# Optimization experiments

Measured on AMD Instinct MI355X. Metric: run time of the kernel, lower is better.

## Reference

```python
"""One layer of a bidirectional hybrid encoder trunk with Hymba-style parallel head groups.

Inputs : x (BATCH, SEQ, D_MODEL) f32, c (BATCH, D_MODEL) f32 conditioning vector,
         positions (BATCH, SEQ) int32, plus per-layer weights stacked over DEPTH.
Output : (BATCH, SEQ, D_MODEL).

Layer l:
  mod = silu(c) @ W_ada + b -> (shift1, scale1, gate1, shift2, scale2, gate2)
  h   = RMSNorm(x) * (1 + scale1) + shift1
  P   = h @ W_in   (one combined projection, columns partitioned among head groups)
    MLA group  : [c_q | c_kv | k_rope]  -> low-rank up-projections, QK-norm, rotary, dense bidirectional softmax
    mLSTM group: [q | k | v | o | gates] -> centred depthwise conv on q,k, forward + backward chunkwise mLSTM scans
  x   = x + gate1 * (concat(MLA heads, mLSTM heads) @ W_out)
  h2  = RMSNorm(x) * (1 + scale2) + shift2
  x   = x + gate2 * (relu(h2 @ W1)^2 @ W2)
"""
import jax, jax.numpy as jnp
from jax import lax
import numpy as np

D_MODEL = 2048
BATCH = 1
SEQ = 8192
DEPTH = 1

N_MLA_HEADS = D_MODEL // 256
MLA_NOPE_DIM = 128
ROPE_DIM = 64
MLA_QK_DIM = MLA_NOPE_DIM + ROPE_DIM
MLA_V_DIM = 128
Q_LORA = D_MODEL // 4
KV_LORA = D_MODEL // 8
ROPE_THETA = 10000.0
Q_BLOCK = 128
MLA_WIDTH = N_MLA_HEADS * MLA_V_DIM

N_MLSTM_HEADS = 4
MLSTM_HEAD_DIM = D_MODEL // 8
MLSTM_WIDTH = N_MLSTM_HEADS * MLSTM_HEAD_DIM
MLSTM_CHUNK = 128
CONV_WIDTH = 5
N_GATE_COLS = 4 * N_MLSTM_HEADS

D_MIX = MLA_WIDTH + MLSTM_WIDTH
D_FF = 4 * D_MODEL
IN_SIZES = (Q_LORA, KV_LORA, ROPE_DIM, MLSTM_WIDTH, MLSTM_WIDTH, MLSTM_WIDTH, MLSTM_WIDTH, N_GATE_COLS)
D_IN = sum(IN_SIZES)
IN_SPLIT_POINTS = tuple(int(v) for v in np.cumsum(IN_SIZES)[:-1])
EPS = 1e-6
M_INIT = -1e30


def rmsnorm(x, g):
    xf = x.astype(jnp.float32)
    y = xf * lax.rsqrt(jnp.mean(xf * xf, axis=-1, keepdims=True) + EPS)
    return (y * g.astype(jnp.float32)).astype(x.dtype)


def modulate(h, shift, scale):
    return h * (1 + scale) + shift


def rope(xp, positions):
    half = ROPE_DIM // 2
    freqs = ROPE_THETA ** (-jnp.arange(half, dtype=jnp.float32) / half)
    ang = positions.astype(jnp.float32)[..., None] * freqs
    cos = jnp.cos(ang)[:, :, None, :]
    sin = jnp.sin(ang)[:, :, None, :]
    x1 = xp[..., :half].astype(jnp.float32)
    x2 = xp[..., half:].astype(jnp.float32)
    out = jnp.concatenate([x1 * cos - x2 * sin, x1 * sin + x2 * cos], axis=-1)
    return out.astype(xp.dtype)


def dense_attention_blocks(q, k, v):
    B, S, H, Dq = q.shape
    nb = S // Q_BLOCK
    qb = q.reshape(B, nb, Q_BLOCK, H, Dq).transpose(1, 0, 2, 3, 4)
    scale = Dq ** -0.5

    def one_block(qi):
        s = jnp.einsum('bqhd,bkhd->bhqk', qi, k).astype(jnp.float32) * scale
        p = jax.nn.softmax(s, axis=-1).astype(v.dtype)
        return jnp.einsum('bhqk,bkhd->bqhd', p, v)

    o = lax.map(one_block, qb)
    return o.transpose(1, 0, 2, 3, 4).reshape(B, S, H * v.shape[-1])


def mlstm_chunkwise(q, k, v, log_i, log_f):
    """Stabilised chunkwise-parallel mLSTM (one direction).
    q, k, v: (B, H, S, d) f32 (k already scaled by d^-0.5); log_i, log_f: (B, H, S) f32.
    C_t = f_t C_{t-1} + i_t v_t k_t^T, n_t = f_t n_{t-1} + i_t k_t,
    h_t = C_t q_t / max(|n_t . q_t|, 1), carried in log-stabilised form with running max m.
    """
    B, H, S, d = q.shape
    L = MLSTM_CHUNK
    nc = S // L
    chunk = lambda t: t.reshape(B, H, nc, L, *t.shape[3:]).swapaxes(0, 2).swapaxes(1, 2)
    qc, kc, vc = chunk(q), chunk(k), chunk(v)
    ic, fc = chunk(log_i), chunk(log_f)
    tril = jnp.tril(jnp.ones((L, L), dtype=bool))

    def step(carry, inp):
        C, n, m = carry
        qt, kt, vt, it, ft = inp
        b = jnp.cumsum(ft, axis=-1)
        log_inter = b + m[..., None]
        logD = jnp.where(tril, b[..., :, None] - b[..., None, :] + it[..., None, :], -jnp.inf)
        m_t = jnp.maximum(log_inter, jnp.max(logD, axis=-1))
        Dm = jnp.exp(logD - m_t[..., None])
        w_inter = jnp.exp(log_inter - m_t)
        scores = jnp.einsum('bhtd,bhsd->bhts', qt, kt) * Dm
        num = jnp.einsum('bhts,bhsd->bhtd', scores, vt) \
            + w_inter[..., None] * jnp.einsum('bhvk,bhtk->bhtv', C, qt)
        den = jnp.sum(scores, axis=-1) + w_inter * jnp.einsum('bhtk,bhk->bht', qt, n)
        h = num / jnp.maximum(jnp.abs(den), jnp.exp(-m_t))[..., None]
        bL = b[..., -1]
        log_w = bL[..., None] - b + it
        m_new = jnp.maximum(bL + m, jnp.max(log_w, axis=-1))
        decay = jnp.exp(bL + m - m_new)
        w = jnp.exp(log_w - m_new[..., None])
        C_new = decay[..., None, None] * C + jnp.einsum('bhs,bhsv,bhsk->bhvk', w, vt, kt)
        n_new = decay[..., None] * n + jnp.einsum('bhs,bhsk->bhk', w, kt)
        return (C_new, n_new, m_new), h

    init = (jnp.zeros((B, H, d, d), jnp.float32),
            jnp.zeros((B, H, d), jnp.float32),
            jnp.full((B, H), M_INIT, jnp.float32))
    _, hs = lax.scan(step, init, (qc, kc, vc, ic, fc))
    return hs.transpose(1, 2, 0, 3, 4).reshape(B, H, S, d)


def setup_inputs(seed: int = 0) -> dict:
    key = jax.random.key(seed)
    ks = jax.random.split(key, 24)
    f32 = jnp.float32
    nrm = lambda k, shape, fan_in, s=1.0: jax.random.normal(k, shape, f32) * (s * fan_in ** -0.5)
    gain = lambda k, shape: 1.0 + 0.05 * jax.random.normal(k, shape, f32)
    gate_base = jnp.concatenate([jnp.zeros((N_MLSTM_HEADS,), f32), jnp.linspace(3.0, 6.0, N_MLSTM_HEADS, dtype=f32),
                                 jnp.zeros((N_MLSTM_HEADS,), f32), jnp.linspace(3.0, 6.0, N_MLSTM_HEADS, dtype=f32)])
    return {
        "x": jax.random.normal(ks[0], (BATCH, SEQ, D_MODEL), f32),
        "c": jax.random.normal(ks[1], (BATCH, D_MODEL), f32),
        "positions": jnp.broadcast_to(jnp.arange(SEQ, dtype=jnp.int32), (BATCH, SEQ)),
        "w_ada": nrm(ks[2], (DEPTH, D_MODEL, 6 * D_MODEL), D_MODEL, 0.5),
        "b_ada": 0.02 * jax.random.normal(ks[3], (DEPTH, 6 * D_MODEL), f32),
        "norm_mix_g": gain(ks[4], (DEPTH, D_MODEL)),
        "w_in": nrm(ks[5], (DEPTH, D_MODEL, D_IN), D_MODEL),
        "b_gates": gate_base + 0.1 * jax.random.normal(ks[6], (DEPTH, N_GATE_COLS), f32),
        "conv_w": nrm(ks[7], (DEPTH, CONV_WIDTH, 2 * MLSTM_WIDTH), CONV_WIDTH),
        "conv_b": 0.02 * jax.random.normal(ks[8], (DEPTH, 2 * MLSTM_WIDTH), f32),
        "q_lora_g": gain(ks[9], (DEPTH, Q_LORA)),
        "w_uq": nrm(ks[10], (DEPTH, Q_LORA, N_MLA_HEADS * MLA_QK_DIM), Q_LORA),
        "kv_lora_g": gain(ks[11], (DEPTH, KV_LORA)),
        "w_ukv": nrm(ks[12], (DEPTH, KV_LORA, N_MLA_HEADS * (MLA_NOPE_DIM + MLA_V_DIM)), KV_LORA),
        "q_norm_g": gain(ks[13], (DEPTH, MLA_QK_DIM)),
        "k_norm_g": gain(ks[14], (DEPTH, MLA_QK_DIM)),
        "mlstm_norm_g": gain(ks[15], (DEPTH, N_MLSTM_HEADS, MLSTM_HEAD_DIM)),
        "w_out": nrm(ks[16], (DEPTH, D_MIX, D_MODEL), D_MIX),
        "norm_mlp_g": gain(ks[17], (DEPTH, D_MODEL)),
        "w_ff1": nrm(ks[18], (DEPTH, D_MODEL, D_FF), D_MODEL),
        "w_ff2": nrm(ks[19], (DEPTH, D_FF, D_MODEL), D_FF),
    }


def reference(x, c, positions, w_ada, b_ada, norm_mix_g, w_in, b_gates, conv_w, conv_b,
              q_lora_g, w_uq, kv_lora_g, w_ukv, q_norm_g, k_norm_g, mlstm_norm_g,
              w_out, norm_mlp_g, w_ff1, w_ff2):
    B, S, D = x.shape
    H, HM, DM = N_MLA_HEADS, N_MLSTM_HEADS, MLSTM_HEAD_DIM
    for l in range(DEPTH):
        mod = jax.nn.silu(c) @ w_ada[l] + b_ada[l]
        shift1, scale1, gate1, shift2, scale2, gate2 = jnp.split(mod[:, None, :], 6, axis=-1)

        h = modulate(rmsnorm(x, norm_mix_g[l]), shift1, scale1)
        proj = h @ w_in[l]
        c_q, c_kv, k_pe, q_m, k_m, v_m, o_m, g_m = jnp.split(proj, IN_SPLIT_POINTS, axis=-1)

        q = (rmsnorm(c_q, q_lora_g[l]) @ w_uq[l]).reshape(B, S, H, MLA_QK_DIM)
        kv = (rmsnorm(c_kv, kv_lora_g[l]) @ w_ukv[l]).reshape(B, S, H, MLA_NOPE_DIM + MLA_V_DIM)
        k_nope, v = kv[..., :MLA_NOPE_DIM], kv[..., MLA_NOPE_DIM:]
        k_full = jnp.concatenate([k_nope, jnp.broadcast_to(k_pe[:, :, None, :], (B, S, H, ROPE_DIM))], axis=-1)
        q = rmsnorm(q, q_norm_g[l])
        k_full = rmsnorm(k_full, k_norm_g[l])
        q = jnp.concatenate([q[..., :MLA_NOPE_DIM], rope(q[..., MLA_NOPE_DIM:], positions)], axis=-1)
        k_full = jnp.concatenate([k_full[..., :MLA_NOPE_DIM], rope(k_full[..., MLA_NOPE_DIM:], positions)], axis=-1)
        attn_out = dense_attention_blocks(q, k_full, v)

        qk = jnp.concatenate([q_m, k_m], axis=-1)
        qk = lax.conv_general_dilated(qk, conv_w[l][:, None, :].astype(qk.dtype), window_strides=(1,),
                                      padding='SAME', dimension_numbers=('NWC', 'WIO', 'NWC'),
                                      feature_group_count=2 * MLSTM_WIDTH)
        qk = jax.nn.silu(qk + conv_b[l])
        to_heads = lambda t: t.reshape(B, S, HM, DM).transpose(0, 2, 1, 3).astype(jnp.float32)
        qh = to_heads(qk[..., :MLSTM_WIDTH])
        kh = to_heads(qk[..., MLSTM_WIDTH:]) * (DM ** -0.5)
        vh = to_heads(v_m)
        gates = (g_m.astype(jnp.float32) + b_gates[l].astype(jnp.float32)).reshape(B, S, 4, HM)
        gates = gates.transpose(2, 0, 3, 1)
        i_fwd, f_fwd, i_bwd, f_bwd = gates[0], gates[1], gates[2], gates[3]
        h_fwd = mlstm_chunkwise(qh, kh, vh, i_fwd, jax.nn.log_sigmoid(f_fwd))
        flip = lambda t: jnp.flip(t, axis=2)
        h_bwd = flip(mlstm_chunkwise(flip(qh), flip(kh), flip(vh), flip(i_bwd), flip(jax.nn.log_sigmoid(f_bwd))))
        hm = (h_fwd + h_bwd).transpose(0, 2, 1, 3)
        hm = rmsnorm(hm, mlstm_norm_g[l]).astype(x.dtype)
        mlstm_out = (jax.nn.sigmoid(o_m).reshape(B, S, HM, DM) * hm).reshape(B, S, MLSTM_WIDTH)

        mixed = jnp.concatenate([attn_out.astype(x.dtype), mlstm_out], axis=-1) @ w_out[l]
        x = x + gate1 * mixed

        h2 = modulate(rmsnorm(x, norm_mlp_g[l]), shift2, scale2)
        y = jnp.square(jax.nn.relu(h2 @ w_ff1[l])) @ w_ff2[l]
        x = x + gate2 * y
    return x
```

## Files before the change

kernel.hip:

```cpp
#include <hip/hip_runtime.h>
#include <hip/hip_cooperative_groups.h>
#include <cstdio>
#include <cstdint>
namespace cg = cooperative_groups;

#ifndef MK_MULTI
#define MK_MULTI 0
#endif

#define LAS __attribute__((address_space(3)))
typedef unsigned short bf16_t;
typedef short bf16x8 __attribute__((ext_vector_type(8)));
typedef short s16x4 __attribute__((ext_vector_type(4)));
typedef float f32x4 __attribute__((ext_vector_type(4)));
typedef float f32x2 __attribute__((ext_vector_type(2)));
typedef float f32x16 __attribute__((ext_vector_type(16)));
typedef unsigned u32x4 __attribute__((ext_vector_type(4)));
typedef unsigned u32x2 __attribute__((ext_vector_type(2)));

constexpr int SEQ = 8192, DM = 2048, DIN = 4944, DINP = 5120, DFF = 8192;
constexpr int NH = 8, DQK = 192, DV = 128, QLORA = 512, KVLORA = 256;
constexpr int HM = 4, DH = 256, LCH = 128, NCH = 64;
constexpr int OFF_CQ = 0, OFF_CKV = 512, OFF_KPE = 768, OFF_QM = 832, OFF_KM = 1856, OFF_VM = 2880, OFF_OM = 3904, OFF_GM = 4928;
constexpr float EPS = 1e-6f;
// ... 11 lines not shown
constexpr size_t WS_AC = 856064;
constexpr size_t WS_WIN = 2 * MiB, WS_WUQ = 22 * MiB, WS_WUKV = 24 * MiB, WS_WOUT = 26 * MiB;
constexpr size_t WS_CST = 34 * MiB;
constexpr size_t WS_W1 = 34 * MiB, WS_W2 = 66 * MiB;
constexpr size_t WS_H = 98 * MiB;
constexpr size_t WS_Q = 98 * MiB;
constexpr size_t WS_MIX = 130 * MiB;
constexpr size_t WS_PROJ = 162 * MiB;
constexpr size_t WS_CQN = 242 * MiB, WS_CKVN = 250 * MiB;
constexpr size_t WS_GATES = 254 * MiB;
constexpr size_t WS_NST = 255 * MiB;
constexpr size_t WS_ACT = 130 * MiB;
constexpr size_t WS_KV = 258 * MiB;
constexpr size_t WS_K = 290 * MiB;
constexpr size_t WS_QH = 314 * MiB, WS_KH = 330 * MiB, WS_KT = 346 * MiB, WS_VT = 362 * MiB;
constexpr size_t WS_END = 378 * MiB;

struct Params {
    const float* x; const float* c; const int* pos; const float* w_ada; const float* b_ada; const float* norm_mix_g; const float* w_in;
    const float* b_gates; const float* conv_w; const float* conv_b; const float* q_lora_g; const float* w_uq; const float* kv_lora_g;
    const float* w_ukv; const float* q_norm_g; const float* k_norm_g; const float* mlstm_norm_g; const float* w_out; const float* norm_mlp_g;
    const float* w_ff1; const float* w_ff2;
    float* out; unsigned char* ws; int ph_lo, ph_hi;
};

#define LAUNDER_V(x) asm volatile("" : "+v"(x))
#define LAUNDER_S(x) asm volatile("" : "+s"(x))
__device__ __forceinline__ int tid_opaque() { int t = threadIdx.x; LAUNDER_V(t); return t; }
__device__ __forceinline__ unsigned cvt_pk_bf16(float lo, float hi) { unsigned r; asm volatile("v_cvt_pk_bf16_f32 %0, %1, %2" : "=v"(r) : "v"(lo), "v"(hi)); return r; }
__device__ __forceinline__ float bf_lo(unsigned w) { return __uint_as_float(w << 16); }
__device__ __forceinline__ float bf_hi(unsigned w) { return __uint_as_float(w & 0xffff0000u); }
// ... 323 lines not shown
    bf16_t* Ow = Ob + (long)(wid * QBLK) * LDO;
#pragma unroll
    for (int r = 0; r < 16; ++r) { const int orow = crow(r, hi);
#pragma unroll
        for (int d0 = 0; d0 < 4; ++d0) Ow[(long)orow * LDO + d0 * 32 + r32] = f2bf(o[d0][r] * rli[r]); }
    __syncthreads();
#undef SLOAD
#undef SWRITE
#undef SWAIT
#undef RESC
}
#undef SBAR
}

template <class RowMap>
__device__ __forceinline__ void transpose_item(const float* __restrict__ W, int K, int N, bf16_t* __restrict__ WT, float* scr, int kb, int nb, int lane, RowMap rm) {
    const int k0 = 64 * kb, n0 = 32 * nb; const int nn = n0 + (lane & 31); const bool ok = nn < N;
#pragma unroll 8
    for (int i = 0; i < 32; ++i) { const int kk = 2 * i + (lane >> 5); scr[kk * 33 + (lane & 31)] = ok ? W[(size_t)(k0 + kk) * N + nn] : 0.f; }
    asm volatile("s_waitcnt lgkmcnt(0)" ::: "memory");
    const int c = lane & 7;
#pragma unroll
    for (int j = 0; j < 4; ++j) { const int nl = (lane >> 3) + 8 * j; const int n = n0 + nl; const float* s = scr + (8 * c) * 33 + nl;
        u32x4 o; o.x = cvt_pk_bf16(s[0 * 33], s[1 * 33]); o.y = cvt_pk_bf16(s[2 * 33], s[3 * 33]); o.z = cvt_pk_bf16(s[4 * 33], s[5 * 33]); o.w = cvt_pk_bf16(s[6 * 33], s[7 * 33]);
        if (n < N) *(u32x4*)(WT + (size_t)rm(n) * K + k0 + 8 * c) = o; }
    asm volatile("s_waitcnt lgkmcnt(0)" ::: "memory");
}
struct RowId { __device__ __forceinline__ int operator()(int n) const { return n; } };
struct RowUq { __device__ __forceinline__ int operator()(int n) const { return (n / DQK) * 256 + (n % DQK); } };

__device__ __forceinline__ void phase0(const Params& P, char* lds, int G) {
    const int tid = tid_opaque(), lane = tid & 63, wave = tid >> 6;
    const int gw = blockIdx.x * NWAVES + wave, NGW = G * NWAVES;
    float* modp = (float*)(P.ws + WS_MODP);
    for (int task = gw; task < 768; task += NGW) {
        const int ks = task / 48, cb = task % 48;
        const float s0 = silu_f(P.c[ks * 128 + lane]), s1 = silu_f(P.c[ks * 128 + 64 + lane]);
        f32x4 acc = {0.f, 0.f, 0.f, 0.f};
        const float* wp = P.w_ada + (size_t)(ks * 128) * (6 * DM) + cb * 256 + lane * 4;
#pragma unroll 8
        for (int kk = 0; kk < 128; ++kk) { const float sv = __shfl(kk < 64 ? s0 : s1, kk & 63); const f32x4 w = *(const f32x4*)(wp + (size_t)kk * (6 * DM)); acc += w * sv; }
        *(f32x4*)(modp + (size_t)ks * (6 * DM) + cb * 256 + lane * 4) = acc;
    }
    float* scr = (float*)(lds + wave * 16384);
    constexpr int I_IN = 32 * 155, I_UQ = 8 * 48, I_UKV = 4 * 64, I_OUT = 32 * 64, NIT = I_IN + I_UQ + I_UKV + I_OUT;
    for (int it = gw; it < NIT; it += NGW) {
        int r = it;
        if (r < I_IN) { transpose_item(P.w_in, DM, DIN, (bf16_t*)(P.ws + WS_WIN), scr, r / 155, r % 155, lane, RowId()); continue; } r -= I_IN;
        if (r < I_UQ) { transpose_item(P.w_uq, QLORA, NH * DQK, (bf16_t*)(P.ws + WS_WUQ), scr, r / 48, r % 48, lane, RowUq()); continue; } r -= I_UQ;
        if (r < I_UKV) { transpose_item(P.w_ukv, KVLORA, NH * 256, (bf16_t*)(P.ws + WS_WUKV), scr, r / 64, r % 64, lane, RowId()); continue; } r -= I_UKV;
        transpose_item(P.w_out, DM, DM, (bf16_t*)(P.ws + WS_WOUT), scr, r / 64, r % 64, lane, RowId());
    }
}
__device__ __forceinline__ void norm_mod_rows(const float* __restrict__ src, const float* __restrict__ g, const float* sh, const float* sc, bf16_t* __restrict__ dst, int G) {
    const int tid = tid_opaque(), lane = tid & 63, wave = tid >> 6;
    const int gw = blockIdx.x * NWAVES + wave, NGW = G * NWAVES;
    for (int row = gw; row < SEQ; row += NGW) {
        const f32x4* xr = (const f32x4*)(src + (size_t)row * DM) + lane;
        f32x4 v[8]; float ss = 0.f;
#pragma unroll
        for (int j = 0; j < 8; ++j) { v[j] = xr[64 * j]; ss += (v[j].x * v[j].x + v[j].y * v[j].y) + (v[j].z * v[j].z + v[j].w * v[j].w); }
        const float rstd = rsqrtf(wave_sum(ss) * (1.f / DM) + EPS);
        u32x2* o8 = (u32x2*)(dst + (size_t)row * DM) + lane;
#pragma unroll
        for (int j = 0; j < 8; ++j) { const int col = lane * 4 + 256 * j; const f32x4 gg = *(const f32x4*)(g + col); const f32x4 s1 = *(const f32x4*)(sc + col), s0 = *(const f32x4*)(sh + col);
            f32x4 y = v[j] * rstd * gg; y = y * (s1 + 1.f) + s0;
// ... 13 lines not shown
        for (int ks = 0; ks < 16; ++ks) a += modp[(size_t)ks * (6 * DM) + n];
        mod[n] = a; }
    __syncthreads();
    norm_mod_rows(P.x, P.norm_mix_g, sh, sc, (bf16_t*)(P.ws + WS_H), G);
    __syncthreads();
}
__device__ __forceinline__ void phase6b(const Params& P, char* lds, int G) {
    const int tid = tid_opaque(), lane = tid & 63, wave = tid >> 6;
    const int gw = blockIdx.x * NWAVES + wave, NGW = G * NWAVES;
    const float* mod = (const float*)(P.ws + WS_MOD);
    float* sh = (float*)lds; float* sc = sh + DM;
    for (int n = tid; n < 2 * DM; n += NTHREADS) sh[n] = mod[3 * DM + n];
    __syncthreads();
    norm_mod_rows(P.out, P.norm_mlp_g, sh, sc, (bf16_t*)(P.ws + WS_H), G);
    __syncthreads();
    float* scr = (float*)(lds + wave * 16384);
    constexpr int I_1 = 32 * 256, I_2 = 128 * 64;
    for (int it = gw; it < I_1 + I_2; it += NGW) {
        if (it < I_1) transpose_item(P.w_ff1, DM, DFF, (bf16_t*)(P.ws + WS_W1), scr, it / 256, it % 256, lane, RowId());
        else { const int r = it - I_1; transpose_item(P.w_ff2, DFF, DM, (bf16_t*)(P.ws + WS_W2), scr, r / 64, r % 64, lane, RowId()); }
    }
}

__device__ __forceinline__ void phase2(const Params& P, char* lds, int G) {
    const int tid = tid_opaque(), lane = tid & 63, wave = tid >> 6;
    const int gw = blockIdx.x * NWAVES + wave, NGW = G * NWAVES;
    const bf16_t* proj = (const bf16_t*)(P.ws + WS_PROJ);
    { bf16_t* cqn = (bf16_t*)(P.ws + WS_CQN); bf16_t* ckvn = (bf16_t*)(P.ws + WS_CKVN);
      float gq[8], gk[8];
#pragma unroll
      for (int e = 0; e < 8; ++e) { gq[e] = P.q_lora_g[lane * 8 + e]; gk[e] = P.kv_lora_g[(lane & 31) * 8 + e]; }
      for (int row = gw; row < SEQ; row += NGW) {
        const u32x4 wq = *(const u32x4*)(proj + (size_t)row * DINP + OFF_CQ + lane * 8);
        const u32x4 wk = *(const u32x4*)(proj + (size_t)row * DINP + OFF_CKV + (lane & 31) * 8);
        float fq[8], fk[8]; unpack8(wq, fq); unpack8(wk, fk);
// ... 76 lines not shown
        const float d0 = i0 - b0, d1 = i1 - b1;
        float pmx = fmaxf(d0, d1);
#pragma unroll
        for (int o = 1; o < 64; o <<= 1) { const float t = __shfl_up(pmx, o); if (lane >= o) pmx = fmaxf(pmx, t); }
        float prev = __shfl_up(pmx, 1); if (lane == 0) prev = -INFINITY;
        const float pm0 = fmaxf(prev, d0), pm1 = pmx;
        const float bL = __shfl(b1, 63), pmL = __shfl(pmx, 63);
        const size_t base = (size_t)(dir * HM + h) * SEQ;
        BC[base + t0] = b0; BC[base + t1] = b1; IG[base + t0] = i0; IG[base + t1] = i1;
        PM[base + t0] = b0 + pm0; PM[base + t1] = b1 + pm1;
        WL[base + t0] = bL - b0 + i0; WL[base + t1] = bL - b1 + i1;
        if (lane == 63) { BL[(dir * HM + h) * NCH + c] = bL; AC[(dir * HM + h) * NCH + c] = bL + pmL; }
      } }
}

__device__ __forceinline__ void m2_block(const Params& P, char* lds, int blk) {
    const int tid = tid_opaque(), lane = tid & 63, wid = tid >> 6, r = lane & 15, g = lane >> 4;
    const int dir = blk >> 7, h = (blk >> 5) & 3, vs = (blk >> 2) & 7, ksl = blk & 3;
    const int vi = wid >> 2, ki = wid & 3, v0 = 32 * vs + 16 * vi, k0 = 64 * ksl + 16 * ki;
    const int dh = dir * HM + h;
    const float* BL = (const float*)(P.ws + WS_BL) + dh * NCH; const float* AC = (const float*)(P.ws + WS_AC) + dh * NCH;
    const float* WL = (const float*)(P.ws + WS_WL) + (size_t)dh * SEQ;
    const bf16_t* KT = (const bf16_t*)(P.ws + WS_KT); const bf16_t* VT = (const bf16_t*)(P.ws + WS_VT);
    bf16_t* CST = (bf16_t*)(P.ws + WS_CST); float* NST = (float*)(P.ws + WS_NST);
    float* s_mA = (float*)lds; float* s_dec = s_mA + NCH;
    if (tid == 0) { float m = -1e30f;
#pragma unroll 1
        for (int st = 0; st < NCH; ++st) { const int c = dir ? NCH - 1 - st : st; const float bL = BL[c], a = AC[c]; const float mn = fmaxf(bL + m, a);
            s_dec[c] = __expf(bL + m - mn); s_mA[c] = mn; m = mn; } }
    __syncthreads();
    const bool do_n = (vs == 0 && vi == 0);
    f32x4 acc = {0.f, 0.f, 0.f, 0.f}; float nacc = 0.f;
    for (int st = 0; st < NCH; ++st) {
        const int c = dir ? NCH - 1 - st : st;
        const size_t hc = (size_t)h * NCH + c;
        u32x4 av[4], bv[4]; f32x4 wl[4][2];
#pragma unroll
        for (int ks = 0; ks < 4; ++ks) { const int s0 = 32 * ks + 8 * g;
            av[ks] = *(const u32x4*)(VT + (hc * DH + v0 + r) * LCH + s0); bv[ks] = *(const u32x4*)(KT + (hc * DH + k0 + r) * LCH + s0);
            wl[ks][0] = *(const f32x4*)(WL + LCH * c + s0); wl[ks][1] = *(const f32x4*)(WL + LCH * c + s0 + 4); }
        { bf16_t* cp = CST + ((size_t)dh * NCH + c) * (DH * DH) + (size_t)(v0 + 4 * g) * DH + k0 + r;
#pragma unroll
          for (int i = 0; i < 4; ++i) cp[(size_t)i * DH] = f2bf(acc[i]);
          if (do_n && g == 0) NST[((size_t)dh * NCH + c) * DH + k0 + r] = nacc; }
        const float dec = s_dec[c], mA = s_mA[c];
        acc = acc * dec; nacc *= dec;
        float nsum = 0.f;
#pragma unroll
        for (int ks = 0; ks < 4; ++ks) {
            float w[8], a[8], b[8];
#pragma unroll
            for (int j = 0; j < 4; ++j) { w[j] = __expf(wl[ks][0][j] - mA); w[4 + j] = __expf(wl[ks][1][j] - mA); }
            unpack8(av[ks], a); unpack8(bv[ks], b);
#pragma unroll
            for (int j = 0; j < 8; ++j) { a[j] *= w[j]; nsum += w[j] * b[j]; }
            const u32x4 aw = pack8(a);
            acc = __builtin_amdgcn_mfma_f32_16x16x32_bf16(*(const bf16x8*)&aw, *(const bf16x8*)&bv[ks], acc, 0, 0, 0);
        }
        nsum += __shfl_xor(nsum, 16); nsum += __shfl_xor(nsum, 32);
        nacc += nsum;
    }
    __syncthreads();
}

constexpr int M3_LV = 1024, M3_LVS = 272, M3_LC = M3_LV + 256 * M3_LVS, M3_LCS = 528;
static_assert(M3_LC + 128 * M3_LCS <= LDS_BYTES, "M3 LDS");
__device__ __forceinline__ void m3_unit(const Params& P, char* lds, int h, int c) {
    const int tid = tid_opaque(), lane = tid & 63, wid = __builtin_amdgcn_readfirstlane(tid >> 6), r = lane & 15, g = lane >> 4;
    const int T0 = LCH * c, tl = 16 * wid + r;
    const char* QHc = (const char*)(P.ws + WS_QH) + ((size_t)h * SEQ + T0 + 16 * wid) * (DH * 2);
    const char* KHc = (const char*)(P.ws + WS_KH) + ((size_t)h * SEQ + T0) * (DH * 2);
    const char* VTc = (const char*)(P.ws + WS_VT) + ((size_t)h * NCH + c) * (DH * LCH * 2);
    const unsigned o512 = (unsigned)(r * 512 + g * 16);
    float* s_mb = (float*)lds; char* LV = lds + M3_LV; char* LC = lds + M3_LC;
    { u32x4 v[8];
#pragma unroll
// ... 99 lines not shown
    char* mx0 = (char*)(P.ws + WS_MIX) + ((size_t)(T0 + 16 * wid) * DM + 1024 + h * DH) * 2;
    const char* gmp = (const char*)(P.mlstm_norm_g + h * DH);
    const unsigned opr = (unsigned)(4 * g * DINP * 2 + r * 2), omx = (unsigned)(4 * g * DM * 2 + r * 2);
#pragma unroll
    for (int vt = 0; vt < 16; ++vt) { const float gm = ldgu<float>(gmp + 64 * vt, (unsigned)r * 4u);
#pragma unroll
        for (int i = 0; i < 4; ++i) { const float om = bf2f(ldgu<bf16_t>(pr0 + i * (DINP * 2) + 32 * vt, opr));
            *(bf16_t*)(mx0 + i * (DM * 2) + 32 * vt + omx) = f2bf(acc[vt][i] * ss[i] * gm * sigmoid_f(om)); }
        if ((vt & 3) == 3) asm volatile("" ::: "memory"); }
    __syncthreads();
}

__device__ __forceinline__ void phase4(const Params& P, int G) {
    const int tid = tid_opaque(), lane = tid & 63, wave = tid >> 6;
    const int gw = blockIdx.x * NWAVES + wave, NGW = G * NWAVES;
    bf16_t* Q = (bf16_t*)(P.ws + WS_Q); bf16_t* K = (bf16_t*)(P.ws + WS_K); const bf16_t* KRAW = (const bf16_t*)(P.ws + WS_KV); const bf16_t* proj = (const bf16_t*)(P.ws + WS_PROJ);
    const int l31 = lane & 31;
    const float gqa = P.q_norm_g[lane], gqb = P.q_norm_g[64 + lane], gqc = P.q_norm_g[128 + l31], gqd = P.q_norm_g[160 + l31];
    const float gka = P.k_norm_g[lane], gkb = P.k_norm_g[64 + lane], gkc = P.k_norm_g[128 + l31], gkd = P.k_norm_g[160 + l31];
    const float freq = powf(10000.0f, -(float)l31 / 32.0f);
    for (int t = gw; t < SEQ; t += NGW) {
        const float ang = (float)P.pos[t] * freq; float sn, cs; sincosf(ang, &sn, &cs);
        const float pc = bf2f(proj[(size_t)t * DINP + OFF_KPE + l31]), pd = bf2f(proj[(size_t)t * DINP + OFF_KPE + 32 + l31]);
#pragma unroll 2
        for (int h = 0; h < NH; ++h) {
            bf16_t* qp = Q + (size_t)t * (NH * DQK) + h * DQK;
            { float a = bf2f(qp[lane]), b = bf2f(qp[64 + lane]), c = bf2f(qp[128 + l31]), d = bf2f(qp[160 + l31]);
              float ss = a * a + b * b + (lane < 32 ? c * c + d * d : 0.f);
              const float rs = rsqrtf(wave_sum(ss) * (1.f / DQK) + EPS);
              a *= rs * gqa; b *= rs * gqb; c *= rs * gqc; d *= rs * gqd;
              qp[lane] = f2bf(a); qp[64 + lane] = f2bf(b);
              if (lane < 32) { qp[128 + lane] = f2bf(c * cs - d * sn); qp[160 + lane] = f2bf(c * sn + d * cs); } }
            { const bf16_t* kp = KRAW + (size_t)t * (NH * 256) + h * 256; bf16_t* ko = K + (size_t)t * (NH * DQK) + h * DQK;
              float a = bf2f(kp[lane]), b = bf2f(kp[64 + lane]), c = pc, d = pd;
              float ss = a * a + b * b + (lane < 32 ? c * c + d * d : 0.f);
              const float rs = rsqrtf(wave_sum(ss) * (1.f / DQK) + EPS);
              a *= rs * gka; b *= rs * gkb; c *= rs * gkc; d *= rs * gkd;
              ko[lane] = f2bf(a); ko[64 + lane] = f2bf(b);
              if (lane < 32) { ko[128 + lane] = f2bf(c * cs - d * sn); ko[160 + lane] = f2bf(c * sn + d * cs); } }
        }
    }
}

struct StoreProj { bf16_t* proj; float* gates;
    __device__ __forceinline__ void operator()(int row, int col, f32x4 v0, f32x4 v1) const {
        u32x4 w; w.x = cvt_pk_bf16(v0[0], v0[1]); w.y = cvt_pk_bf16(v0[2], v0[3]); w.z = cvt_pk_bf16(v1[0], v1[1]); w.w = cvt_pk_bf16(v1[2], v1[3]);
        *(u32x4*)(proj + (size_t)row * DINP + col) = w;
        if (col >= OFF_GM && col < OFF_GM + 16) { float* gp = gates + (size_t)row * 16 + (col - OFF_GM); *(f32x4*)gp = v0; *(f32x4*)(gp + 4) = v1; } } };
struct StoreQ { bf16_t* q;
    __device__ __forceinline__ void operator()(int row, int col, f32x4 v0, f32x4 v1) const {
        const int h = col >> 8, ct = col & 255;
        if (ct < DQK) { u32x4 w; w.x = cvt_pk_bf16(v0[0], v0[1]); w.y = cvt_pk_bf16(v0[2], v0[3]); w.z = cvt_pk_bf16(v1[0], v1[1]); w.w = cvt_pk_bf16(v1[2], v1[3]);
            *(u32x4*)(q + (size_t)row * (NH * DQK) + h * DQK + ct) = w; } } };
struct StoreKV { bf16_t* kv;
// ... 20 lines not shown
#define CAS __attribute__((address_space(4)))
__device__ __forceinline__ Params load_params(const CAS Params* kp) {
#if defined(__HIP_DEVICE_COMPILE__)
    unsigned long long kv = (unsigned long long)kp; asm volatile("" : "+s"(kv)); return *(const CAS Params*)kv;
#else
    return Params{};
#endif
}
__global__ void __launch_bounds__(NTHREADS, 2) fwd_kernel(Params Pk) {
    extern __shared__ __attribute__((aligned(16))) char lds[];
    const CAS Params* kp = (const CAS Params*)__builtin_amdgcn_kernarg_segment_ptr();
    const int G0 = gridDim.x; const int bx0 = blockIdx.x;
    const int vcu0 = (G0 % 8 == 0) ? (bx0 % 8) * (G0 / 8) + bx0 / 8 : bx0;
    LAS unsigned char* ldsl = (LAS unsigned char*)lds;
    const int ph_lo = Pk.ph_lo, ph_hi = Pk.ph_hi;
    for (int ph = ph_lo; ph < ph_hi; ++ph) {
        int G = G0, bx = bx0, vcu = vcu0; asm volatile("" : "+s"(G), "+s"(bx), "+s"(vcu));
        switch (ph) {
        case 0: if (PH_ON(0)) { const Params P = load_params(kp); phase0(P, lds, G); } break;
        case 1: if (PH_ON(1)) { const Params P = load_params(kp); phase1a(P, lds, G); } break;
        case 2: if (PH_ON(2)) { const Params P = load_params(kp); unsigned char* ws = P.ws;
                  pg8::Gemm g{(const bf16_t*)(ws + WS_H), (const bf16_t*)(ws + WS_WIN), SEQ, DINP, DM}; pg8::StaticOrder S; S.init(SEQ, DINP, G, bx);
                  pg8::Epi8<StoreProj> E{{(bf16_t*)(ws + WS_PROJ), (float*)(ws + WS_GATES)}};
                  pg8::gemm_phase<pg8::Epi8<StoreProj>, pg8::StaticOrder, true, true>(ldsl, g, S, E); } break;
        case 3: if (PH_ON(3)) { const Params P = load_params(kp); phase2(P, lds, G); } break;
        case 4: if (PH_ON(4)) {
#ifndef NO_G4
#ifndef NO_G4A
                  { const Params P = load_params(kp); unsigned char* ws = P.ws;
                    pg8::Gemm g{(const bf16_t*)(ws + WS_CQN), (const bf16_t*)(ws + WS_WUQ), SEQ, NH * 256, QLORA}; pg8::StaticOrder S; S.init(SEQ, NH * 256, G, bx);
                    pg8::Epi8<StoreQ> E{{(bf16_t*)(ws + WS_Q)}};
                    pg8::gemm_phase<pg8::Epi8<StoreQ>, pg8::StaticOrder, true, true>(ldsl, g, S, E); }
#endif
#ifndef NO_G4B
                  { const Params P = load_params(kp); unsigned char* ws = P.ws;
                    pg8::Gemm g{(const bf16_t*)(ws + WS_CKVN), (const bf16_t*)(ws + WS_WUKV), SEQ, NH * 256, KVLORA}; pg8::StaticOrder S; S.init(SEQ, NH * 256, G, bx);
                    pg8::Epi8<StoreKV> E{{(bf16_t*)(ws + WS_KV)}};
                    pg8::gemm_phase<pg8::Epi8<StoreKV>, pg8::StaticOrder, true, true>(ldsl, g, S, E); }
#endif
#endif
#ifndef NO_M2
                  { const Params P = load_params(kp); for (int b = bx; b < 256; b += G) m2_block(P, lds, b); }
#endif
                  } break;
        case 5: if (PH_ON(5)) { const Params P = load_params(kp); phase4(P, G); } break;
        case 6: if (PH_ON(6)) {
#ifndef NO_ATT
                  { const Params P = load_params(kp); unsigned char* ws = P.ws;
                  for (int u = vcu; u < NH * (SEQ / 256); u += G) { const int h = u >> 5, qb = u & 31;
                      att::attn_unit((const bf16_t*)(ws + WS_Q) + (size_t)(qb * 256) * att::LDQ + h * DQK, (const bf16_t*)(ws + WS_K) + h * DQK, (const bf16_t*)(ws + WS_KV) + h * 256 + 128,
                                     (bf16_t*)(ws + WS_MIX) + (size_t)(qb * 256) * DM + h * DV, SEQ, lds); } }
#endif
#ifndef NO_M3
                  { const Params P = load_params(kp); for (int u = vcu; u < HM * NCH; u += G) m3_unit(P, lds, u >> 6, u & 63); }
#endif
                  } break;
        case 7: if (PH_ON(7)) { const Params P = load_params(kp); unsigned char* ws = P.ws;
                  pg8::Gemm g{(const bf16_t*)(ws + WS_MIX), (const bf16_t*)(ws + WS_WOUT), SEQ, DM, DM}; pg8::StaticOrder S; S.init(SEQ, DM, G, bx);
                  pg8::Epi4<StoreX1> E{{P.x, (const float*)(ws + WS_MOD) + 2 * DM, P.out}};
                  pg8::gemm_phase<pg8::Epi4<StoreX1>, pg8::StaticOrder, true, true>(ldsl, g, S, E); } break;
        case 8: if (PH_ON(8)) { const Params P = load_params(kp); phase6b(P, lds, G); } break;
        case 9: if (PH_ON(9)) { const Params P = load_params(kp); unsigned char* ws = P.ws;
                  pg8::Gemm g{(const bf16_t*)(ws + WS_H), (const bf16_t*)(ws + WS_W1), SEQ, DFF, DM}; pg8::StaticOrder S; S.init(SEQ, DFF, G, bx);
                  pg8::Epi8<StoreAct> E{{(bf16_t*)(ws + WS_ACT)}};
                  pg8::gemm_phase<pg8::Epi8<StoreAct>, pg8::StaticOrder, true, true>(ldsl, g, S, E); } break;
        case 10: if (PH_ON(10)) { const Params P = load_params(kp); unsigned char* ws = P.ws;
                  pg8::Gemm g{(const bf16_t*)(ws + WS_ACT), (const bf16_t*)(ws + WS_W2), SEQ, DM, DFF}; pg8::StaticOrder S; S.init(SEQ, DM, G, bx);
                  pg8::Epi4<StoreX1> E{{P.out, (const float*)(ws + WS_MOD) + 5 * DM, P.out}};
                  pg8::gemm_phase<pg8::Epi4<StoreX1>, pg8::StaticOrder, true, true>(ldsl, g, S, E); } break;
        default: break;
        }
        if (ph + 1 < ph_hi) { cg::this_grid().sync(); }
    }
}

extern "C" void kernel_launch(void* const* d_in, const int* in_sizes, int n_in, void* d_out, int out_size, void* d_ws, size_t ws_size, hipStream_t stream) {
    static int grid = 0;
    if (grid == 0) {
        if (n_in != 21 || out_size != SEQ * DM || ws_size < WS_END) { fprintf(stderr, "kernel_launch: unexpected shapes n_in %d out %d ws %zu\n", n_in, out_size, ws_size); grid = -1; return; }
        int dev = 0, cus = 0, per_cu = 0;
        if (hipGetDevice(&dev) != hipSuccess || hipDeviceGetAttribute(&cus, hipDeviceAttributeMultiprocessorCount, dev) != hipSuccess) { grid = -1; return; }
        if (hipFuncSetAttribute((const void*)fwd_kernel, hipFuncAttributeMaxDynamicSharedMemorySize, LDS_BYTES) != hipSuccess) { fprintf(stderr, "kernel_launch: hipFuncSetAttribute failed\n"); grid = -1; return; }
        if (hipOccupancyMaxActiveBlocksPerMultiprocessor(&per_cu, (const void*)fwd_kernel, NTHREADS, LDS_BYTES) != hipSuccess || per_cu < 1) { fprintf(stderr, "kernel_launch: occupancy query says %d\n", per_cu); per_cu = 1; }
        (void)hipGetLastError();
        grid = cus * 1;
    }
    if (grid < 0) return;
// ... 17 lines not shown
```

Before: 1.912 ms.

## Vectorize weight transposes, precompute rope table, LDS-pipeline mLSTM state scan, vectorize QK-norm

Weight transposes now use 64x64 tiles with float4 global loads in place of 64x32 tiles with scalar loads. A cos/sin rotary table is precomputed once in phase 0, and the QK-norm/rope phase is rewritten so each lane handles 8 contiguous elements with 128-bit loads and stores and shuffle-based reductions. The mLSTM state-accumulation block gains an 8-deep register ring and a double-buffered, XOR-swizzled LDS staging of K/V chunks, with exp weights precomputed into LDS. A compile-time phase-duplication hook for timing experiments is also added; it is off by default.

```diff
diff --git a/kernel.hip b/kernel.hip
--- a/kernel.hip
+++ b/kernel.hip
@@ -49,7 +49,8 @@
 constexpr size_t WS_KV = 258 * MiB;
 constexpr size_t WS_K = 290 * MiB;
 constexpr size_t WS_QH = 314 * MiB, WS_KH = 330 * MiB, WS_KT = 346 * MiB, WS_VT = 362 * MiB;
-constexpr size_t WS_END = 378 * MiB;
+constexpr size_t WS_ROPE = 378 * MiB;
+constexpr size_t WS_END = 380 * MiB;
 
 struct Params {
     const float* x; const float* c; const int* pos; const float* w_ada; const float* b_ada; const float* norm_mix_g; const float* w_in;
@@ -403,15 +404,17 @@
 }
 
 template <class RowMap>
-__device__ __forceinline__ void transpose_item(const float* __restrict__ W, int K, int N, bf16_t* __restrict__ WT, float* scr, int kb, int nb, int lane, RowMap rm) {
-    const int k0 = 64 * kb, n0 = 32 * nb; const int nn = n0 + (lane & 31); const bool ok = nn < N;
-#pragma unroll 8
-    for (int i = 0; i < 32; ++i) { const int kk = 2 * i + (lane >> 5); scr[kk * 33 + (lane & 31)] = ok ? W[(size_t)(k0 + kk) * N + nn] : 0.f; }
+__device__ __forceinline__ void transpose_tile(const float* __restrict__ W, int K, int N, bf16_t* __restrict__ WT, float* scr, int kb, int nb, int lane, RowMap rm) {
+    const int k0 = 64 * kb, n0 = 64 * nb; const int nq = 4 * (lane & 15), kr = lane >> 4; const bool ok = (n0 + nq) < N;
+    const float* wp = W + (size_t)(k0 + kr) * N + n0 + nq;
+#pragma unroll 4
+    for (int i = 0; i < 16; ++i) { f32x4 v = {0.f, 0.f, 0.f, 0.f}; if (ok) v = *(const f32x4*)(wp + (size_t)(4 * i) * N);
+        float* d = scr + nq * 65 + 4 * i + kr; d[0] = v[0]; d[65] = v[1]; d[130] = v[2]; d[195] = v[3]; }
     asm volatile("s_waitcnt lgkmcnt(0)" ::: "memory");
     const int c = lane & 7;
 #pragma unroll
-    for (int j = 0; j < 4; ++j) { const int nl = (lane >> 3) + 8 * j; const int n = n0 + nl; const float* s = scr + (8 * c) * 33 + nl;
-        u32x4 o; o.x = cvt_pk_bf16(s[0 * 33], s[1 * 33]); o.y = cvt_pk_bf16(s[2 * 33], s[3 * 33]); o.z = cvt_pk_bf16(s[4 * 33], s[5 * 33]); o.w = cvt_pk_bf16(s[6 * 33], s[7 * 33]);
+    for (int j = 0; j < 8; ++j) { const int nl = (lane >> 3) + 8 * j; const int n = n0 + nl; const float* sp = scr + nl * 65 + 8 * c;
+        u32x4 o; o.x = cvt_pk_bf16(sp[0], sp[1]); o.y = cvt_pk_bf16(sp[2], sp[3]); o.z = cvt_pk_bf16(sp[4], sp[5]); o.w = cvt_pk_bf16(sp[6], sp[7]);
         if (n < N) *(u32x4*)(WT + (size_t)rm(n) * K + k0 + 8 * c) = o; }
     asm volatile("s_waitcnt lgkmcnt(0)" ::: "memory");
 }
@@ -431,14 +434,16 @@
         for (int kk = 0; kk < 128; ++kk) { const float sv = __shfl(kk < 64 ? s0 : s1, kk & 63); const f32x4 w = *(const f32x4*)(wp + (size_t)kk * (6 * DM)); acc += w * sv; }
         *(f32x4*)(modp + (size_t)ks * (6 * DM) + cb * 256 + lane * 4) = acc;
     }
-    float* scr = (float*)(lds + wave * 16384);
-    constexpr int I_IN = 32 * 155, I_UQ = 8 * 48, I_UKV = 4 * 64, I_OUT = 32 * 64, NIT = I_IN + I_UQ + I_UKV + I_OUT;
+    { f32x2* rt = (f32x2*)(P.ws + WS_ROPE); const int i = lane & 31; const float freq = powf(10000.0f, -(float)i / 32.0f);
+      for (int t = 2 * gw + (lane >> 5); t < SEQ; t += 2 * NGW) { float sn, cs; sincosf((float)P.pos[t] * freq, &sn, &cs); rt[(size_t)t * 32 + i] = (f32x2){cs, sn}; } }
+    float* scr = (float*)(lds + wave * 17408);
+    constexpr int I_IN = 32 * 78, I_UQ = 8 * 24, I_UKV = 4 * 32, I_OUT = 32 * 32, NIT = I_IN + I_UQ + I_UKV + I_OUT;
     for (int it = gw; it < NIT; it += NGW) {
         int r = it;
-        if (r < I_IN) { transpose_item(P.w_in, DM, DIN, (bf16_t*)(P.ws + WS_WIN), scr, r / 155, r % 155, lane, RowId()); continue; } r -= I_IN;
-        if (r < I_UQ) { transpose_item(P.w_uq, QLORA, NH * DQK, (bf16_t*)(P.ws + WS_WUQ), scr, r / 48, r % 48, lane, RowUq()); continue; } r -= I_UQ;
-        if (r < I_UKV) { transpose_item(P.w_ukv, KVLORA, NH * 256, (bf16_t*)(P.ws + WS_WUKV), scr, r / 64, r % 64, lane, RowId()); continue; } r -= I_UKV;
-        transpose_item(P.w_out, DM, DM, (bf16_t*)(P.ws + WS_WOUT), scr, r / 64, r % 64, lane, RowId());
+        if (r < I_IN) { transpose_tile(P.w_in, DM, DIN, (bf16_t*)(P.ws + WS_WIN), scr, r / 78, r % 78, lane, RowId()); continue; } r -= I_IN;
+        if (r < I_UQ) { transpose_tile(P.w_uq, QLORA, NH * DQK, (bf16_t*)(P.ws + WS_WUQ), scr, r / 24, r % 24, lane, RowUq()); continue; } r -= I_UQ;
+        if (r < I_UKV) { transpose_tile(P.w_ukv, KVLORA, NH * 256, (bf16_t*)(P.ws + WS_WUKV), scr, r / 32, r % 32, lane, RowId()); continue; } r -= I_UKV;
+        transpose_tile(P.w_out, DM, DM, (bf16_t*)(P.ws + WS_WOUT), scr, r / 32, r % 32, lane, RowId());
     }
 }
 __device__ __forceinline__ void norm_mod_rows(const float* __restrict__ src, const float* __restrict__ g, const float* sh, const float* sc, bf16_t* __restrict__ dst, int G) {
@@ -482,11 +487,11 @@
     __syncthreads();
     norm_mod_rows(P.out, P.norm_mlp_g, sh, sc, (bf16_t*)(P.ws + WS_H), G);
     __syncthreads();
-    float* scr = (float*)(lds + wave * 16384);
-    constexpr int I_1 = 32 * 256, I_2 = 128 * 64;
+    float* scr = (float*)(lds + wave * 17408);
+    constexpr int I_1 = 32 * 128, I_2 = 128 * 32;
     for (int it = gw; it < I_1 + I_2; it += NGW) {
-        if (it < I_1) transpose_item(P.w_ff1, DM, DFF, (bf16_t*)(P.ws + WS_W1), scr, it / 256, it % 256, lane, RowId());
-        else { const int r = it - I_1; transpose_item(P.w_ff2, DFF, DM, (bf16_t*)(P.ws + WS_W2), scr, r / 64, r % 64, lane, RowId()); }
+        if (it < I_1) transpose_tile(P.w_ff1, DM, DFF, (bf16_t*)(P.ws + WS_W1), scr, it / 128, it % 128, lane, RowId());
+        else { const int r = it - I_1; transpose_tile(P.w_ff2, DFF, DM, (bf16_t*)(P.ws + WS_W2), scr, r / 32, r % 32, lane, RowId()); }
     }
 }
 
@@ -593,6 +598,8 @@
       } }
 }
 
+constexpr int M2_W = 1024, M2_T0 = M2_W + SEQ * 4, M2_TB = 96 * 256;
+static_assert(M2_T0 + 2 * M2_TB <= LDS_BYTES, "M2 LDS");
 __device__ __forceinline__ void m2_block(const Params& P, char* lds, int blk) {
     const int tid = tid_opaque(), lane = tid & 63, wid = tid >> 6, r = lane & 15, g = lane >> 4;
     const int dir = blk >> 7, h = (blk >> 5) & 3, vs = (blk >> 2) & 7, ksl = blk & 3;
@@ -600,45 +607,63 @@
     const int dh = dir * HM + h;
     const float* BL = (const float*)(P.ws + WS_BL) + dh * NCH; const float* AC = (const float*)(P.ws + WS_AC) + dh * NCH;
     const float* WL = (const float*)(P.ws + WS_WL) + (size_t)dh * SEQ;
-    const bf16_t* KT = (const bf16_t*)(P.ws + WS_KT); const bf16_t* VT = (const bf16_t*)(P.ws + WS_VT);
     bf16_t* CST = (bf16_t*)(P.ws + WS_CST); float* NST = (float*)(P.ws + WS_NST);
-    float* s_mA = (float*)lds; float* s_dec = s_mA + NCH;
+    float* s_mA = (float*)lds; float* s_dec = s_mA + NCH; float* s_w = (float*)(lds + M2_W);
     if (tid == 0) { float m = -1e30f;
 #pragma unroll 1
         for (int st = 0; st < NCH; ++st) { const int c = dir ? NCH - 1 - st : st; const float bL = BL[c], a = AC[c]; const float mn = fmaxf(bL + m, a);
             s_dec[c] = __expf(bL + m - mn); s_mA[c] = mn; m = mn; } }
     __syncthreads();
+    for (int t = tid; t < SEQ; t += NTHREADS) s_w[t] = __expf(WL[t] - s_mA[t >> 7]);
+    const int srow = tid >> 4, sslot = tid & 15;
+    const char* gV = (const char*)(P.ws + WS_VT) + ((size_t)h * NCH * DH + 32 * vs + srow) * (LCH * 2) + sslot * 16;
+    const char* gK = (const char*)(P.ws + WS_KT) + ((size_t)h * NCH * DH + 64 * ksl + srow) * (LCH * 2) + sslot * 16;
+    const int lw = srow * 256 + ((sslot ^ (srow & 15)) << 4);
+    const int la = (16 * vi + r) * 256, lb = (32 + 16 * ki + r) * 256;
+    char* tb = lds + M2_T0;
+    u32x4 ring[8][3];
+#define M2_LOAD(slot, stp) do { const int c_ = dir ? NCH - 1 - (stp) : (stp); const size_t co_ = (size_t)c_ * (DH * LCH * 2); \
+        ring[slot][0] = *(const u32x4*)(gV + co_); ring[slot][1] = *(const u32x4*)(gK + co_); ring[slot][2] = *(const u32x4*)(gK + co_ + 32 * LCH * 2); } while (0)
+#define M2_WRITE(slot, buf) do { char* d_ = tb + (buf) * M2_TB + lw; *(u32x4*)d_ = ring[slot][0]; *(u32x4*)(d_ + 8192) = ring[slot][1]; *(u32x4*)(d_ + 16384) = ring[slot][2]; } while (0)
+#pragma unroll
+    for (int d = 0; d < 8; ++d) M2_LOAD(d, d);
+    M2_WRITE(0, 0);
     const bool do_n = (vs == 0 && vi == 0);
     f32x4 acc = {0.f, 0.f, 0.f, 0.f}; float nacc = 0.f;
-    for (int st = 0; st < NCH; ++st) {
-        const int c = dir ? NCH - 1 - st : st;
-        const size_t hc = (size_t)h * NCH + c;
-        u32x4 av[4], bv[4]; f32x4 wl[4][2];
-#pragma unroll
-        for (int ks = 0; ks < 4; ++ks) { const int s0 = 32 * ks + 8 * g;
-            av[ks] = *(const u32x4*)(VT + (hc * DH + v0 + r) * LCH + s0); bv[ks] = *(const u32x4*)(KT + (hc * DH + k0 + r) * LCH + s0);
-            wl[ks][0] = *(const f32x4*)(WL + LCH * c + s0); wl[ks][1] = *(const f32x4*)(WL + LCH * c + s0 + 4); }
-        { bf16_t* cp = CST + ((size_t)dh * NCH + c) * (DH * DH) + (size_t)(v0 + 4 * g) * DH + k0 + r;
-#pragma unroll
-          for (int i = 0; i < 4; ++i) cp[(size_t)i * DH] = f2bf(acc[i]);
-          if (do_n && g == 0) NST[((size_t)dh * NCH + c) * DH + k0 + r] = nacc; }
-        const float dec = s_dec[c], mA = s_mA[c];
-        acc = acc * dec; nacc *= dec;
-        float nsum = 0.f;
-#pragma unroll
-        for (int ks = 0; ks < 4; ++ks) {
-            float w[8], a[8], b[8];
-#pragma unroll
-            for (int j = 0; j < 4; ++j) { w[j] = __expf(wl[ks][0][j] - mA); w[4 + j] = __expf(wl[ks][1][j] - mA); }
-            unpack8(av[ks], a); unpack8(bv[ks], b);
-#pragma unroll
-            for (int j = 0; j < 8; ++j) { a[j] *= w[j]; nsum += w[j] * b[j]; }
-            const u32x4 aw = pack8(a);
-            acc = __builtin_amdgcn_mfma_f32_16x16x32_bf16(*(const bf16x8*)&aw, *(const bf16x8*)&bv[ks], acc, 0, 0, 0);
+#pragma unroll 1
+    for (int st8 = 0; st8 < NCH; st8 += 8) {
+#pragma unroll
+        for (int u = 0; u < 8; ++u) {
+            const int st = st8 + u;
+            const int c = dir ? NCH - 1 - st : st;
+            asm volatile("s_waitcnt lgkmcnt(0)" ::: "memory"); __builtin_amdgcn_s_barrier(); asm volatile("" ::: "memory");
+            if (st + 1 < NCH) M2_WRITE((u + 1) & 7, (u + 1) & 1);
+            if (st + 8 < NCH) M2_LOAD(u, st + 8);
+            { bf16_t* cp = CST + ((size_t)dh * NCH + c) * (DH * DH) + (size_t)(v0 + 4 * g) * DH + k0 + r;
+#pragma unroll
+              for (int i = 0; i < 4; ++i) cp[(size_t)i * DH] = f2bf(acc[i]);
+              if (do_n && g == 0) NST[((size_t)dh * NCH + c) * DH + k0 + r] = nacc; }
+            const float dec = s_dec[c];
+            acc = acc * dec; nacc *= dec;
+            float nsum = 0.f;
+            const char* tbuf = tb + (u & 1) * M2_TB;
+#pragma unroll
+            for (int ks = 0; ks < 4; ++ks) {
+                const int sl = ((4 * ks + g) ^ r) << 4;
+                const u32x4 av = *(const u32x4*)(tbuf + la + sl), bv = *(const u32x4*)(tbuf + lb + sl);
+                const f32x4 w0 = *(const f32x4*)(s_w + LCH * c + 32 * ks + 8 * g), w1 = *(const f32x4*)(s_w + LCH * c + 32 * ks + 8 * g + 4);
+                float a[8], b[8]; unpack8(av, a); unpack8(bv, b);
+#pragma unroll
+                for (int j = 0; j < 4; ++j) { a[j] *= w0[j]; a[4 + j] *= w1[j]; nsum += w0[j] * b[j] + w1[j] * b[4 + j]; }
+                const u32x4 aw = pack8(a);
+                acc = __builtin_amdgcn_mfma_f32_16x16x32_bf16(*(const bf16x8*)&aw, *(const bf16x8*)&bv, acc, 0, 0, 0);
+            }
+            nsum += __shfl_xor(nsum, 16); nsum += __shfl_xor(nsum, 32);
+            nacc += nsum;
         }
-        nsum += __shfl_xor(nsum, 16); nsum += __shfl_xor(nsum, 32);
-        nacc += nsum;
-    }
+    }
+#undef M2_LOAD
+#undef M2_WRITE
     __syncthreads();
 }
 
@@ -768,30 +793,38 @@
 __device__ __forceinline__ void phase4(const Params& P, int G) {
     const int tid = tid_opaque(), lane = tid & 63, wave = tid >> 6;
     const int gw = blockIdx.x * NWAVES + wave, NGW = G * NWAVES;
-    bf16_t* Q = (bf16_t*)(P.ws + WS_Q); bf16_t* K = (bf16_t*)(P.ws + WS_K); const bf16_t* KRAW = (const bf16_t*)(P.ws + WS_KV); const bf16_t* proj = (const bf16_t*)(P.ws + WS_PROJ);
-    const int l31 = lane & 31;
-    const float gqa = P.q_norm_g[lane], gqb = P.q_norm_g[64 + lane], gqc = P.q_norm_g[128 + l31], gqd = P.q_norm_g[160 + l31];
-    const float gka = P.k_norm_g[lane], gkb = P.k_norm_g[64 + lane], gkc = P.k_norm_g[128 + l31], gkd = P.k_norm_g[160 + l31];
-    const float freq = powf(10000.0f, -(float)l31 / 32.0f);
+    bf16_t* Q = (bf16_t*)(P.ws + WS_Q); bf16_t* K = (bf16_t*)(P.ws + WS_K); const bf16_t* KV = (const bf16_t*)(P.ws + WS_KV); const bf16_t* proj = (const bf16_t*)(P.ws + WS_PROJ);
+    const f32x4* rt = (const f32x4*)(P.ws + WS_ROPE);
+    const int i = lane & 7, hh = lane >> 3; const bool lo = i < 4;
+    float gq[3][8], gk[3][8];
+#pragma unroll
+    for (int j = 0; j < 3; ++j)
+#pragma unroll
+        for (int e = 0; e < 8; ++e) { gq[j][e] = P.q_norm_g[8 * (i + 8 * j) + e]; gk[j][e] = P.k_norm_g[8 * (i + 8 * j) + e]; }
     for (int t = gw; t < SEQ; t += NGW) {
-        const float ang = (float)P.pos[t] * freq; float sn, cs; sincosf(ang, &sn, &cs);
-        const float pc = bf2f(proj[(size_t)t * DINP + OFF_KPE + l31]), pd = bf2f(proj[(size_t)t * DINP + OFF_KPE + 32 + l31]);
-#pragma unroll 2
-        for (int h = 0; h < NH; ++h) {
-            bf16_t* qp = Q + (size_t)t * (NH * DQK) + h * DQK;
-            { float a = bf2f(qp[lane]), b = bf2f(qp[64 + lane]), c = bf2f(qp[128 + l31]), d = bf2f(qp[160 + l31]);
-              float ss = a * a + b * b + (lane < 32 ? c * c + d * d : 0.f);
-              const float rs = rsqrtf(wave_sum(ss) * (1.f / DQK) + EPS);
-              a *= rs * gqa; b *= rs * gqb; c *= rs * gqc; d *= rs * gqd;
-              qp[lane] = f2bf(a); qp[64 + lane] = f2bf(b);
-              if (lane < 32) { qp[128 + lane] = f2bf(c * cs - d * sn); qp[160 + lane] = f2bf(c * sn + d * cs); } }
-            { const bf16_t* kp = KRAW + (size_t)t * (NH * 256) + h * 256; bf16_t* ko = K + (size_t)t * (NH * DQK) + h * DQK;
-              float a = bf2f(kp[lane]), b = bf2f(kp[64 + lane]), c = pc, d = pd;
-              float ss = a * a + b * b + (lane < 32 ? c * c + d * d : 0.f);
-              const float rs = rsqrtf(wave_sum(ss) * (1.f / DQK) + EPS);
-              a *= rs * gka; b *= rs * gkb; c *= rs * gkc; d *= rs * gkd;
-              ko[lane] = f2bf(a); ko[64 + lane] = f2bf(b);
-              if (lane < 32) { ko[128 + lane] = f2bf(c * cs - d * sn); ko[160 + lane] = f2bf(c * sn + d * cs); } }
+        float cs[8], sn[8];
+#pragma unroll
+        for (int e2 = 0; e2 < 4; ++e2) { const f32x4 v = rt[(size_t)t * 16 + 4 * (i & 3) + e2]; cs[2 * e2] = v[0]; sn[2 * e2] = v[1]; cs[2 * e2 + 1] = v[2]; sn[2 * e2 + 1] = v[3]; }
+#pragma unroll
+        for (int which = 0; which < 2; ++which) {
+            u32x4 w0, w1, w2; bf16_t* dst;
+            if (which == 0) { bf16_t* qp = Q + (size_t)t * (NH * DQK) + hh * DQK + 8 * i; w0 = *(const u32x4*)qp; w1 = *(const u32x4*)(qp + 64); w2 = *(const u32x4*)(qp + 128); dst = qp; }
+            else { const bf16_t* kp = KV + (size_t)t * (NH * 256) + hh * 256 + 8 * i; w0 = *(const u32x4*)kp; w1 = *(const u32x4*)(kp + 64);
+                   w2 = *(const u32x4*)(proj + (size_t)t * DINP + OFF_KPE + 8 * i); dst = K + (size_t)t * (NH * DQK) + hh * DQK + 8 * i; }
+            float a0[8], a1[8], a2[8]; unpack8(w0, a0); unpack8(w1, a1); unpack8(w2, a2);
+            float ss = 0.f;
+#pragma unroll
+            for (int e = 0; e < 8; ++e) ss += a0[e] * a0[e] + a1[e] * a1[e] + a2[e] * a2[e];
+            ss += __shfl_xor(ss, 1); ss += __shfl_xor(ss, 2); ss += __shfl_xor(ss, 4);
+            const float rs = rsqrtf(ss * (1.f / DQK) + EPS);
+#pragma unroll
+            for (int e = 0; e < 8; ++e) { const float g0 = which ? gk[0][e] : gq[0][e], g1 = which ? gk[1][e] : gq[1][e], g2 = which ? gk[2][e] : gq[2][e];
+                a0[e] *= rs * g0; a1[e] *= rs * g1; a2[e] *= rs * g2; }
+            float o2[8];
+#pragma unroll
+            for (int e = 0; e < 8; ++e) { const float pr = __shfl_xor(a2[e], 4);
+                o2[e] = lo ? (a2[e] * cs[e] - pr * sn[e]) : (pr * sn[e] + a2[e] * cs[e]); }
+            *(u32x4*)dst = pack8(a0); *(u32x4*)(dst + 64) = pack8(a1); *(u32x4*)(dst + 128) = pack8(o2);
         }
     }
 }
@@ -842,7 +875,14 @@
     const int vcu0 = (G0 % 8 == 0) ? (bx0 % 8) * (G0 / 8) + bx0 / 8 : bx0;
     LAS unsigned char* ldsl = (LAS unsigned char*)lds;
     const int ph_lo = Pk.ph_lo, ph_hi = Pk.ph_hi;
+#ifndef DUP_PH
+#define DUP_PH (-1)
+#endif
+#ifndef DUP_SUB
+#define DUP_SUB 0
+#endif
     for (int ph = ph_lo; ph < ph_hi; ++ph) {
+      for (int rep = 0; rep < ((ph == DUP_PH) ? 2 : 1); ++rep) {
         int G = G0, bx = bx0, vcu = vcu0; asm volatile("" : "+s"(G), "+s"(bx), "+s"(vcu));
         switch (ph) {
         case 0: if (PH_ON(0)) { const Params P = load_params(kp); phase0(P, lds, G); } break;
@@ -855,32 +895,32 @@
         case 4: if (PH_ON(4)) {
 #ifndef NO_G4
 #ifndef NO_G4A
-                  { const Params P = load_params(kp); unsigned char* ws = P.ws;
+                  if (rep == 0 || DUP_SUB == 0 || DUP_SUB == 1) { const Params P = load_params(kp); unsigned char* ws = P.ws;
                     pg8::Gemm g{(const bf16_t*)(ws + WS_CQN), (const bf16_t*)(ws + WS_WUQ), SEQ, NH * 256, QLORA}; pg8::StaticOrder S; S.init(SEQ, NH * 256, G, bx);
                     pg8::Epi8<StoreQ> E{{(bf16_t*)(ws + WS_Q)}};
                     pg8::gemm_phase<pg8::Epi8<StoreQ>, pg8::StaticOrder, true, true>(ldsl, g, S, E); }
 #endif
 #ifndef NO_G4B
-                  { const Params P = load_params(kp); unsigned char* ws = P.ws;
+                  if (rep == 0 || DUP_SUB == 0 || DUP_SUB == 2) { const Params P = load_params(kp); unsigned char* ws = P.ws;
                     pg8::Gemm g{(const bf16_t*)(ws + WS_CKVN), (const bf16_t*)(ws + WS_WUKV), SEQ, NH * 256, KVLORA}; pg8::StaticOrder S; S.init(SEQ, NH * 256, G, bx);
                     pg8::Epi8<StoreKV> E{{(bf16_t*)(ws + WS_KV)}};
                     pg8::gemm_phase<pg8::Epi8<StoreKV>, pg8::StaticOrder, true, true>(ldsl, g, S, E); }
 #endif
 #endif
 #ifndef NO_M2
-                  { const Params P = load_params(kp); for (int b = bx; b < 256; b += G) m2_block(P, lds, b); }
+                  if (rep == 0 || DUP_SUB == 0 || DUP_SUB == 3) { const Params P = load_params(kp); for (int b = bx; b < 256; b += G) m2_block(P, lds, b); }
 #endif
                   } break;
         case 5: if (PH_ON(5)) { const Params P = load_params(kp); phase4(P, G); } break;
         case 6: if (PH_ON(6)) {
 #ifndef NO_ATT
-                  { const Params P = load_params(kp); unsigned char* ws = P.ws;
+                  if (rep == 0 || DUP_SUB == 0 || DUP_SUB == 1) { const Params P = load_params(kp); unsigned char* ws = P.ws;
                   for (int u = vcu; u < NH * (SEQ / 256); u += G) { const int h = u >> 5, qb = u & 31;
                       att::attn_unit((const bf16_t*)(ws + WS_Q) + (size_t)(qb * 256) * att::LDQ + h * DQK, (const bf16_t*)(ws + WS_K) + h * DQK, (const bf16_t*)(ws + WS_KV) + h * 256 + 128,
                                      (bf16_t*)(ws + WS_MIX) + (size_t)(qb * 256) * DM + h * DV, SEQ, lds); } }
 #endif
 #ifndef NO_M3
-                  { const Params P = load_params(kp); for (int u = vcu; u < HM * NCH; u += G) m3_unit(P, lds, u >> 6, u & 63); }
+                  if (rep == 0 || DUP_SUB == 0 || DUP_SUB == 2) { const Params P = load_params(kp); for (int u = vcu; u < HM * NCH; u += G) m3_unit(P, lds, u >> 6, u & 63); }
 #endif
                   } break;
         case 7: if (PH_ON(7)) { const Params P = load_params(kp); unsigned char* ws = P.ws;
@@ -898,7 +938,8 @@
                   pg8::gemm_phase<pg8::Epi4<StoreX1>, pg8::StaticOrder, true, true>(ldsl, g, S, E); } break;
         default: break;
         }
-        if (ph + 1 < ph_hi) { cg::this_grid().sync(); }
+        if (ph + 1 < ph_hi || rep == 0 && ph == DUP_PH) { cg::this_grid().sync(); }
+      }
     }
 }
 
```

Result: faster. 1.705 ms (-10.8%).
